# Kernel optimization log

Hardware: AMD Instinct MI355X
Metric: run time of the kernel (lower is better)

Reference implementation:

```python
"""Bidirectional hybrid encoder trunk: DEPTH post-norm (DeepNorm) layers.

Each layer:
  z = x @ w_in  (single combined input projection, columns partitioned into
      [attention q | k | v | RG-LRU input | RG-LRU gelu gate | merge gate attn | merge gate rnn])
  branch A: banded-block sliding-window GQA (|i-j| <= 128) with partial rotary
            (first quarter of head dims, theta 5e5) and a learned per-head sink logit
  branch B: bidirectional RG-LRU (Griffin recurrent block): per-direction short
            width-4 depthwise conv (causal forward / anti-causal backward) and
            per-direction RG-LRU, directions summed, times gelu gate branch
  merge   : m = sigmoid(g_a) * (A @ w_proj_attn) + sigmoid(g_r) * (B @ w_proj_rnn)
  x <- LN(alpha * x + m @ w_out)
  channel mixer: GeGLU MLP with centred width-3 depthwise conv on the gate branch
  per-layer embedding: sigmoid(x @ w_ple_gate) * (p[i] @ w_ple)
  x <- LN(alpha * x + ffn(x) + ple)

Inputs: x (BATCH, SEQ, D_MODEL), p (DEPTH, BATCH, SEQ, 256), weights stacked over DEPTH.
Output: (BATCH, SEQ, D_MODEL).
"""
import jax, jax.numpy as jnp
from jax import lax
import numpy as np

D_MODEL = 1024
BATCH = 8
SEQ = 2048
DEPTH = 4

N_HEADS = 8
N_KV_HEADS = 2
HEAD_DIM = 128
Q_GROUP = N_HEADS // N_KV_HEADS
WINDOW = 128
BLOCK = 128
ROPE_THETA = 500000.0
ROPE_DIM = HEAD_DIM // 4
D_RNN = D_MODEL
N_RNN_BLOCKS = 4
RNN_BLOCK_W = D_RNN // N_RNN_BLOCKS
RNN_CONV_W = 4
RG_C = 8.0
D_FF = 3 * D_MODEL
FFN_CONV_W = 3
D_PLE = 256
LN_EPS = 1e-5
DN_ALPHA = (2 * DEPTH) ** 0.25
DN_BETA = (8 * DEPTH) ** -0.25

Q_WIDTH = N_HEADS * HEAD_DIM
KV_WIDTH = N_KV_HEADS * HEAD_DIM
IN_SIZES = (Q_WIDTH, KV_WIDTH, KV_WIDTH, D_RNN, D_RNN, D_MODEL, D_MODEL)
D_IN = sum(IN_SIZES)


def layer_norm(x, g, b):
    xf = x.astype(jnp.float32)
    mu = jnp.mean(xf, axis=-1, keepdims=True)
    var = jnp.mean(jnp.square(xf - mu), axis=-1, keepdims=True)
    y = (xf - mu) * lax.rsqrt(var + LN_EPS) * g.astype(jnp.float32) + b.astype(jnp.float32)
    return y.astype(x.dtype)


def rope_tables(seq_len, dtype):
    pos = jnp.arange(seq_len, dtype=jnp.float32)
    inv = ROPE_THETA ** (-jnp.arange(0, ROPE_DIM, 2, dtype=jnp.float32) / ROPE_DIM)
    ang = pos[:, None] * inv[None, :]
    return jnp.cos(ang).astype(dtype), jnp.sin(ang).astype(dtype)


def partial_rope(x, cos, sin):
    half = ROPE_DIM // 2
    x1, x2, rest = x[..., :half], x[..., half:ROPE_DIM], x[..., ROPE_DIM:]
    c = cos[None, :, None, :]
    s = sin[None, :, None, :]
    return jnp.concatenate([x1 * c - x2 * s, x2 * c + x1 * s, rest], axis=-1)


def band_blocks(t):
    bsz, s = t.shape[:2]
    nb = s // BLOCK
    tp = jnp.pad(t, ((0, 0), (BLOCK, BLOCK), (0, 0), (0, 0)))
    tb = tp.reshape(bsz, nb + 2, BLOCK, *t.shape[2:])
    return jnp.concatenate([tb[:, :-2], tb[:, 1:-1], tb[:, 2:]], axis=2)


def local_attention(q, k, v, sink):
    bsz, s = q.shape[:2]
    nb = s // BLOCK
    qb = q.reshape(bsz, nb, BLOCK, N_KV_HEADS, Q_GROUP, HEAD_DIM)
    kb = band_blocks(k)
    vb = band_blocks(v)
    logits = jnp.einsum('bnqhgd,bnkhd->bnhgqk', qb, kb,
                        preferred_element_type=jnp.float32) * (HEAD_DIM ** -0.5)
    qi = jnp.arange(BLOCK)[:, None]
    kj = jnp.arange(3 * BLOCK)[None, :]
    band = jnp.abs(kj - BLOCK - qi) <= WINDOW
    kpos = jnp.arange(nb)[:, None] * BLOCK - BLOCK + jnp.arange(3 * BLOCK)[None, :]
    in_range = (kpos >= 0) & (kpos < s)
    valid = band[None] & in_range[:, None, :]
    logits = jnp.where(valid[None, :, None, None], logits, -1e30)
    sink_col = jnp.broadcast_to(
        sink.astype(jnp.float32).reshape(1, 1, N_KV_HEADS, Q_GROUP, 1, 1),
        logits.shape[:-1] + (1,))
    probs = jax.nn.softmax(jnp.concatenate([logits, sink_col], axis=-1), axis=-1)[..., :-1]
    out = jnp.einsum('bnhgqk,bnkhd->bnqhgd', probs.astype(v.dtype), vb)
    return out.reshape(bsz, s, Q_WIDTH)


def directional_conv(x, w, b, reverse):
    kw = w.shape[0]
    s = x.shape[1]
    if reverse:
        xp = jnp.pad(x, ((0, 0), (0, kw - 1), (0, 0)))
        y = sum(w[k] * xp[:, k:k + s] for k in range(kw))
    else:
        xp = jnp.pad(x, ((0, 0), (kw - 1, 0), (0, 0)))
        y = sum(w[k] * xp[:, kw - 1 - k:kw - 1 - k + s] for k in range(kw))
    return y + b


def centred_conv(x, w, b):
    kw = w.shape[0]
    s = x.shape[1]
    pad = (kw - 1) // 2
    xp = jnp.pad(x, ((0, 0), (pad, pad), (0, 0)))
    return sum(w[k] * xp[:, k:k + s] for k in range(kw)) + b


def rg_lru(x, w_a, b_a, w_x, b_x, lam, reverse):
    bsz, s, c = x.shape
    xb = x.reshape(bsz, s, N_RNN_BLOCKS, RNN_BLOCK_W)
    gate_a = jax.nn.sigmoid(jnp.einsum('bsnc,ncd->bsnd', xb, w_a).reshape(bsz, s, c) + b_a)
    gate_x = jax.nn.sigmoid(jnp.einsum('bsnc,ncd->bsnd', xb, w_x).reshape(bsz, s, c) + b_x)
    log_a = -RG_C * gate_a.astype(jnp.float32) * jax.nn.softplus(-lam.astype(jnp.float32))
    a = jnp.exp(log_a)
    mult = jnp.sqrt(-jnp.expm1(2.0 * log_a))
    start = jnp.arange(s) == (s - 1 if reverse else 0)
    mult = jnp.where(start[None, :, None], 1.0, mult)
    u = x.astype(jnp.float32) * gate_x.astype(jnp.float32) * mult

    def combine(left, right):
        a_l, b_l = left
        a_r, b_r = right
        return a_l * a_r, a_r * b_l + b_r

    _, h = lax.associative_scan(combine, (a, u), reverse=reverse, axis=1)
    return h.astype(x.dtype)


def setup_inputs(seed: int = 0) -> dict:
    key = jax.random.key(seed)
    ks = jax.random.split(key, 32)
    f32 = jnp.float32
    L = DEPTH

    def nrm(k, shape, scale):
        return jax.random.normal(k, shape, f32) * scale

    rad = jax.random.uniform(ks[10], (L, 2, D_RNN), f32, 0.9, 0.999)
    return {
        "x": jax.random.normal(ks[0], (BATCH, SEQ, D_MODEL), f32),
        "p": jax.random.normal(ks[1], (DEPTH, BATCH, SEQ, D_PLE), f32),
        "ln_in_g": 1.0 + nrm(ks[2], (D_MODEL,), 0.02),
        "ln_in_b": nrm(ks[3], (D_MODEL,), 0.02),
        "w_in": nrm(ks[4], (L, D_MODEL, D_IN), D_MODEL ** -0.5),
        "attn_sink": nrm(ks[5], (L, N_HEADS), 0.5),
        "rnn_conv_w": nrm(ks[6], (L, 2, RNN_CONV_W, D_RNN), RNN_CONV_W ** -0.5),
        "rnn_conv_b": nrm(ks[7], (L, 2, D_RNN), 0.02),
        "rg_w_a": nrm(ks[8], (L, 2, N_RNN_BLOCKS, RNN_BLOCK_W, RNN_BLOCK_W), RNN_BLOCK_W ** -0.5),
        "rg_b_a": nrm(ks[9], (L, 2, D_RNN), 0.02),
        "rg_w_x": nrm(ks[11], (L, 2, N_RNN_BLOCKS, RNN_BLOCK_W, RNN_BLOCK_W), RNN_BLOCK_W ** -0.5),
        "rg_b_x": nrm(ks[12], (L, 2, D_RNN), 0.02),
        "rg_lambda": jnp.log(rad) - jnp.log1p(-rad),
        "w_proj_attn": nrm(ks[13], (L, Q_WIDTH, D_MODEL), Q_WIDTH ** -0.5),
        "w_proj_rnn": nrm(ks[14], (L, D_RNN, D_MODEL), D_RNN ** -0.5),
        "w_out": nrm(ks[15], (L, D_MODEL, D_MODEL), DN_BETA * D_MODEL ** -0.5),
        "ln1_g": 1.0 + nrm(ks[16], (L, D_MODEL), 0.02),
        "ln1_b": nrm(ks[17], (L, D_MODEL), 0.02),
        "w_up": nrm(ks[18], (L, D_MODEL, 2 * D_FF), D_MODEL ** -0.5),
        "ffn_conv_w": nrm(ks[19], (L, FFN_CONV_W, D_FF), FFN_CONV_W ** -0.5),
        "ffn_conv_b": nrm(ks[20], (L, D_FF), 0.02),
        "w_down": nrm(ks[21], (L, D_FF, D_MODEL), DN_BETA * D_FF ** -0.5),
        "w_ple": nrm(ks[22], (L, D_PLE, D_MODEL), DN_BETA * D_PLE ** -0.5),
        "w_ple_gate": nrm(ks[23], (L, D_MODEL, D_MODEL), D_MODEL ** -0.5),
        "ln2_g": 1.0 + nrm(ks[24], (L, D_MODEL), 0.02),
        "ln2_b": nrm(ks[25], (L, D_MODEL), 0.02),
    }


def reference(x, p, ln_in_g, ln_in_b, w_in, attn_sink, rnn_conv_w, rnn_conv_b,
              rg_w_a, rg_b_a, rg_w_x, rg_b_x, rg_lambda, w_proj_attn, w_proj_rnn,
              w_out, ln1_g, ln1_b, w_up, ffn_conv_w, ffn_conv_b, w_down,
              w_ple, w_ple_gate, ln2_g, ln2_b):
    bsz, s, _ = x.shape
    cos, sin = rope_tables(s, x.dtype)
    split_points = np.cumsum(IN_SIZES)[:-1].tolist()
    h = layer_norm(x, ln_in_g, ln_in_b)
    for i in range(DEPTH):
        z = h @ w_in[i]
        q, k, v, xr, yr, ga, gr = jnp.split(z, split_points, axis=-1)
        q = partial_rope(q.reshape(bsz, s, N_HEADS, HEAD_DIM), cos, sin)
        k = partial_rope(k.reshape(bsz, s, N_KV_HEADS, HEAD_DIM), cos, sin)
        v = v.reshape(bsz, s, N_KV_HEADS, HEAD_DIM)
        attn = local_attention(q, k, v, attn_sink[i])

        xf = directional_conv(xr, rnn_conv_w[i, 0], rnn_conv_b[i, 0], False)
        xb = directional_conv(xr, rnn_conv_w[i, 1], rnn_conv_b[i, 1], True)
        hr = (rg_lru(xf, rg_w_a[i, 0], rg_b_a[i, 0], rg_w_x[i, 0], rg_b_x[i, 0], rg_lambda[i, 0], False)
              + rg_lru(xb, rg_w_a[i, 1], rg_b_a[i, 1], rg_w_x[i, 1], rg_b_x[i, 1], rg_lambda[i, 1], True))
        rnn = hr * jax.nn.gelu(yr)

        merged = (jax.nn.sigmoid(ga) * (attn @ w_proj_attn[i])
                  + jax.nn.sigmoid(gr) * (rnn @ w_proj_rnn[i]))
        h = layer_norm(DN_ALPHA * h + merged @ w_out[i], ln1_g[i], ln1_b[i])

        gate, val = jnp.split(h @ w_up[i], 2, axis=-1)
        gate = centred_conv(gate, ffn_conv_w[i], ffn_conv_b[i])
        ffn = (jax.nn.gelu(gate) * val) @ w_down[i]
        ple = jax.nn.sigmoid(h @ w_ple_gate[i]) * (p[i] @ w_ple[i])
        h = layer_norm(DN_ALPHA * h + ffn + ple, ln2_g[i], ln2_b[i])
    return h
```

## Files before the change

### kernel.hip

```cpp
#include <hip/hip_runtime.h>
#include <hip/hip_cooperative_groups.h>
#include <cstdio>
#include <cstdint>
namespace cg = cooperative_groups;

#define LAS __attribute__((address_space(3)))
#define DI __device__ __forceinline__
typedef unsigned short bf16;
typedef short bf16x8 __attribute__((ext_vector_type(8)));
typedef float f32x4 __attribute__((ext_vector_type(4)));
typedef float f32x16 __attribute__((ext_vector_type(16)));
typedef unsigned u32x4 __attribute__((ext_vector_type(4)));
typedef unsigned u32x2 __attribute__((ext_vector_type(2)));
typedef __bf16 bf16x2_t __attribute__((ext_vector_type(2)));
typedef float f32x2_t __attribute__((ext_vector_type(2)));

constexpr int BATCH = 8, SEQ = 2048, D = 1024, DEPTH = 4, M = BATCH * SEQ;
constexpr int NH = 8, NKV = 2, HD = 128, DIN = 5632, DFF = 3072, DPLE = 256;
constexpr float LN_EPS = 1e-5f;
constexpr float DN_ALPHA = 1.6817928305074290f;
constexpr float LOG2E = 1.4426950408889634f;
constexpr float QSCALE = 0.08838834764831845f * LOG2E;

constexpr size_t MiB = 1u << 20;
constexpr size_t WS_ROPE = 0;
constexpr size_t WS_BAR = 512 * 1024;
constexpr size_t WS_W = 1 * MiB;
constexpr size_t W_IN = 0, W_G = W_IN + (size_t)DIN * D, W_PA = W_G + 8 * 512 * 256, W_PR = W_PA + (size_t)D * D, W_O = W_PR + (size_t)D * 2 * D,
                 W_UP = W_O + (size_t)D * D, W_DN = W_UP + (size_t)2 * DFF * D, W_PLE = W_DN + (size_t)D * DFF, W_PG = W_PLE + (size_t)D * DPLE, W_END = W_PG + (size_t)D * D;
static_assert(W_END * 2 <= 42 * MiB, "weights");
constexpr size_t WS_PB = WS_W + 42 * MiB;
constexpr size_t WS_HB = WS_PB + 8 * MiB;
constexpr size_t WS_Z = WS_HB + 32 * MiB;
constexpr size_t WS_ATT = WS_Z + 176 * MiB;
constexpr size_t WS_XFB = WS_ATT + 32 * MiB;
constexpr size_t WS_EXTRA = WS_XFB + 64 * MiB;
constexpr size_t WS_END = WS_EXTRA + 64 * MiB;
static_assert(WS_END <= 440 * MiB, "ws");
constexpr size_t Z_Q = 0, Z_K = (size_t)M * 1024, Z_V = (size_t)M * 1280, Z_XR = (size_t)M * 1536, Z_GY = (size_t)M * 2560, Z_SA = (size_t)M * 3584, Z_SR = (size_t)M * 4608;

constexpr int LDS_BYTES = 139264;
// ... 93 lines not shown
        for (int t = 0; t < nt; t += 2) {
            const bool last = (t == nt - 2);
            const char* a1 = cA + (size_t)(t + 1) * kstep;
            const char* a2 = last ? nA : cA + (size_t)(t + 2) * kstep; const char* b2 = last ? nB : cB + (size_t)(t + 2) * kstep;
            const char* a3 = a2 + kstep; const char* b3 = b2 + kstep;
            PG8_LDB(B0, 0, 0); PG8_LDB(B1, 0, 1); PG8_SCHED; PG8_LDA(At, 0, 0); PG8_STAGE(PG8_SA(1, 1), a1 + hstepA, voffA);
            PG8_WAIT_V(8); PG8_WAIT_L(0); PG8_BAR; PG8_MMA(0, 0, At, B0); PG8_MMA(0, 1, At, B1); PG8_BAR; PG8_SCHED;
            PG8_LDA(At, 0, 1); PG8_STAGE(PG8_SB(0, 0), b2, voffB); PG8_STAGE(PG8_SB(0, 1), b2 + hstepB, voffB); PG8_STAGE(PG8_SA(0, 0), a2, voffA);
            PG8_WAIT_V(8); PG8_WAIT_L(0); PG8_BAR; PG8_MMA(1, 0, At, B0); PG8_MMA(1, 1, At, B1); PG8_BAR; PG8_SCHED;
            PG8_LDB(B0, 1, 0); PG8_LDB(B1, 1, 1); PG8_SCHED; PG8_LDA(At, 1, 0); PG8_STAGE(PG8_SA(0, 1), a2 + hstepA, voffA);
            PG8_WAIT_V(8); PG8_WAIT_L(0); PG8_BAR; PG8_MMA(0, 0, At, B0); PG8_MMA(0, 1, At, B1); PG8_BAR; PG8_SCHED;
            PG8_LDA(At, 1, 1); PG8_STAGE(PG8_SB(1, 0), b3, voffB); PG8_STAGE(PG8_SB(1, 1), b3 + hstepB, voffB); PG8_STAGE(PG8_SA(1, 0), a3, voffA);
            PG8_WAIT_V(8); PG8_WAIT_L(0); PG8_BAR; PG8_MMA(1, 0, At, B0); PG8_MMA(1, 1, At, B1); PG8_BAR; PG8_SCHED;
        }
        if (wr == 0) PG8_BAR;
        E(acc, cur, wr, wc, fr, fq);
        if (!has_next) break;
#pragma unroll
        for (int a = 0; a < 2; ++a)
#pragma unroll
            for (int b = 0; b < 2; ++b)
#pragma unroll
                for (int m = 0; m < 4; ++m)
#pragma unroll
                    for (int n = 0; n < 2; ++n) acc[a][b][m][n] = (f32x4){0.f, 0.f, 0.f, 0.f};
        cur = nxt; cA = nA; cB = nB; ++ui;
        if (wr == 1) PG8_BAR;
    }
    PG8_WAIT_V(0);
    PG8_BAR;
    PG8_SCHED;
#undef PG8_SA
#undef PG8_SB
#undef PG8_STAGE
#undef PG8_LDA
#undef PG8_LDB
#undef PG8_MMA
#undef PG8_WAIT_V
#undef PG8_WAIT_L
#undef PG8_BAR
#undef PG8_SCHED
}
}
using pg8::Unit;
typedef f32x4 AccT[2][2][4][2];
#define EPI_ARGS const f32x4 (&acc)[2][2][4][2], const Unit& u, int wr, int wc, int fr, int fq
#define EPI_FOR_ROWS _Pragma("unroll") for (int ai = 0; ai < 2; ++ai) _Pragma("unroll") for (int m = 0; m < 4; ++m)
#define EPI_ROW (u.pm * 256 + ai * 128 + wr * 64 + m * 16 + fr)
#define EPI_V8(bj) { acc[ai][bj][m][0][0], acc[ai][bj][m][0][1], acc[ai][bj][m][0][2], acc[ai][bj][m][0][3], acc[ai][bj][m][1][0], acc[ai][bj][m][1][1], acc[ai][bj][m][1][2], acc[ai][bj][m][1][3] }

struct EpiIn {
    bf16* Z; const float* rope;
    DI void operator()(EPI_ARGS) const {
        const int pn = u.pn; size_t base; int ldc, colt, mode;
        if (pn < 4) { base = Z_Q; ldc = 1024; colt = pn * 256; mode = 0; }
        else if (pn == 4) { base = Z_K; ldc = 256; colt = 0; mode = 0; }
        else if (pn == 5) { base = Z_V; ldc = 256; colt = 0; mode = 1; }
        else { const int arr = (pn - 6) >> 2; base = (size_t)M * (1536 + 1024 * arr); ldc = 1024; colt = ((pn - 6) & 3) * 256; mode = arr == 0 ? 1 : (arr == 1 ? 2 : 3); }
        const float qs = pn < 4 ? QSCALE : 1.f;
        const bool rope_w = (mode == 0) && (wc == 0);
        EPI_FOR_ROWS {
            const int row = EPI_ROW;
            bf16* rowp = Z + base + (size_t)row * ldc + colt + wc * 32 + 8 * fq;
            f32x4 cs[4];
            if (rope_w) { const f32x4* rp = (const f32x4*)(rope + ((row & (SEQ - 1)) * 16 + 8 * (fq & 1)) * 2);
#pragma unroll
// ... 10 lines not shown
#pragma unroll
                    for (int e = 0; e < 8; ++e) v[e] *= qs;
                } else if (mode == 2) {
#pragma unroll
                    for (int e = 0; e < 8; ++e) v[e] = gelu_t(v[e]);
                } else if (mode == 3) {
#pragma unroll
                    for (int e = 0; e < 8; ++e) v[e] = sigm(v[e]);
                }
                *(u32x4*)(rowp + bj * 128) = pack8(v);
            }
        }
    }
};
struct EpiGate {
    const bf16* XFB; bf16* LA; bf16* U; const float* b_a; const float* b_x; const float* lam;
    DI void operator()(EPI_ARGS) const {
        const int dir = u.g >> 2, blk = u.g & 3;
        const int ch0 = blk * 256 + u.pn * 128 + wc * 32 + 8 * fq;
        float ba[8], bx[8], cl[8];
#pragma unroll
        for (int e = 0; e < 8; ++e) { ba[e] = b_a[dir * 1024 + ch0 + e]; bx[e] = b_x[dir * 1024 + ch0 + e];
            const float l = lam[dir * 1024 + ch0 + e]; cl[e] = -8.f * __builtin_amdgcn_logf(1.f + __builtin_amdgcn_exp2f(-LOG2E * l)); }
        EPI_FOR_ROWS {
            const int row = EPI_ROW; const int t = row & (SEQ - 1);
            const bool start = dir ? (t == SEQ - 1) : (t == 0);
            const size_t off = ((size_t)dir * M + row) * 1024 + ch0;
            float x[8]; unpack8(*(const u32x4*)(XFB + off), x);
            const float va[8] = EPI_V8(0); const float vx[8] = EPI_V8(1);
            float la[8], uu[8];
#pragma unroll
            for (int e = 0; e < 8; ++e) { const float ra = sigm(va[e] + ba[e]), gx = sigm(vx[e] + bx[e]); la[e] = ra * cl[e];
                const float mult = start ? 1.f : __builtin_amdgcn_sqrtf(fmaxf(1.f - __builtin_amdgcn_exp2f(2.f * la[e]), 0.f)); uu[e] = x[e] * gx * mult; }
            *(u32x4*)(LA + off) = pack8(la); *(u32x4*)(U + off) = pack8(uu);
            __builtin_amdgcn_sched_barrier(0);
        }
    }
};
enum { EP_PA = 0, EP_PR, EP_OUT, EP_PLE1, EP_PLE2, EP_DOWN, EP_UP };
template <int MODE> struct EpiX {
    float* F;
    float* TR;
    const bf16* S;
    bf16* O;
    DI void operator()(EPI_ARGS) const {
        EPI_FOR_ROWS {
            const int row = EPI_ROW;
#pragma unroll
            for (int bj = 0; bj < 2; ++bj) {
                const int col = u.pn * 256 + bj * 128 + wc * 32 + 8 * fq;
                float v[8] = EPI_V8(bj);
                if constexpr (MODE == EP_UP) { *(u32x4*)(O + (size_t)row * (2 * DFF) + col) = pack8(v); }
                else {
                    const size_t off = (size_t)row * 1024 + col;
                    if constexpr (MODE == EP_PA) { float s[8]; unpack8(*(const u32x4*)(S + off), s);
// ... 6 lines not shown
                        *(f32x4*)(F + off + 4) = (f32x4){DN_ALPHA * t1[0] + v[4], DN_ALPHA * t1[1] + v[5], DN_ALPHA * t1[2] + v[6], DN_ALPHA * t1[3] + v[7]}; }
                    if constexpr (MODE == EP_PLE1) { *(f32x4*)(F + off) = (f32x4){v[0], v[1], v[2], v[3]}; *(f32x4*)(F + off + 4) = (f32x4){v[4], v[5], v[6], v[7]}; }
                    if constexpr (MODE == EP_PLE2) { const f32x4 p0 = *(const f32x4*)(F + off), p1 = *(const f32x4*)(F + off + 4); const f32x4 t0 = *(const f32x4*)(TR + off), t1 = *(const f32x4*)(TR + off + 4);
                        *(f32x4*)(TR + off) = (f32x4){DN_ALPHA * t0[0] + sigm(v[0]) * p0[0], DN_ALPHA * t0[1] + sigm(v[1]) * p0[1], DN_ALPHA * t0[2] + sigm(v[2]) * p0[2], DN_ALPHA * t0[3] + sigm(v[3]) * p0[3]};
                        *(f32x4*)(TR + off + 4) = (f32x4){DN_ALPHA * t1[0] + sigm(v[4]) * p1[0], DN_ALPHA * t1[1] + sigm(v[5]) * p1[1], DN_ALPHA * t1[2] + sigm(v[6]) * p1[2], DN_ALPHA * t1[3] + sigm(v[7]) * p1[3]}; }
                    if constexpr (MODE == EP_DOWN) { const f32x4 t0 = *(const f32x4*)(F + off), t1 = *(const f32x4*)(F + off + 4);
                        *(f32x4*)(F + off) = (f32x4){t0[0] + v[0], t0[1] + v[1], t0[2] + v[2], t0[3] + v[3]}; *(f32x4*)(F + off + 4) = (f32x4){t1[0] + v[4], t1[1] + v[5], t1[2] + v[6], t1[3] + v[7]}; }
                }
            }
            if constexpr (MODE == EP_PLE2 || MODE == EP_PR) __builtin_amdgcn_sched_barrier(0);
            else if constexpr (MODE != EP_UP && MODE != EP_PLE1) { if (m & 1) __builtin_amdgcn_sched_barrier(0); }
        }
    }
};

DI float dpp_ror1(float v) { return __int_as_float(__builtin_amdgcn_update_dpp(0, __float_as_int(v), 0x121, 0xf, 0xf, false)); }
DI float dpp_ror15(float v) { return __int_as_float(__builtin_amdgcn_update_dpp(0, __float_as_int(v), 0x12F, 0xf, 0xf, false)); }
constexpr size_t SIDE_STRIDE = 3 * DFF;
struct EpiUpG {
    bf16* ACT; float* SIDE; const float* fw; const float* fb; LAS float* xch;
    DI void operator()(EPI_ARGS) const {
        const int ch0 = u.pn * 128 + wc * 32 + 8 * fq;
        float w0[8], w1[8], w2[8], bb[8];
        { const f32x4 a0 = *(const f32x4*)(fw + ch0), a1 = *(const f32x4*)(fw + ch0 + 4), b0 = *(const f32x4*)(fw + DFF + ch0), b1 = *(const f32x4*)(fw + DFF + ch0 + 4),
                      c0 = *(const f32x4*)(fw + 2 * DFF + ch0), c1 = *(const f32x4*)(fw + 2 * DFF + ch0 + 4), d0 = *(const f32x4*)(fb + ch0), d1 = *(const f32x4*)(fb + ch0 + 4);
#pragma unroll
          for (int e = 0; e < 4; ++e) { w0[e] = a0[e]; w0[e + 4] = a1[e]; w1[e] = b0[e]; w1[e + 4] = b1[e]; w2[e] = c0[e]; w2[e + 4] = c1[e]; bb[e] = d0[e]; bb[e + 4] = d1[e]; } }
#pragma unroll
        for (int ai = 0; ai < 2; ++ai) { const int gi = 2 * ai + wr;
            if (fr == 0) { LAS float* p = xch + ((gi * 4 + wc) * 2 + 0) * 32 + 8 * fq; *(LAS f32x4*)p = acc[ai][0][0][0]; *(LAS f32x4*)(p + 4) = acc[ai][0][0][1]; }
            if (fr == 15) { LAS float* p = xch + ((gi * 4 + wc) * 2 + 1) * 32 + 8 * fq; *(LAS f32x4*)p = acc[ai][0][3][0]; *(LAS f32x4*)(p + 4) = acc[ai][0][3][1]; } }
        LDS_WAIT(); __builtin_amdgcn_s_barrier(); asm volatile("" ::: "memory");
        const bool seq_first = (u.pm & 7) == 0, seq_last = (u.pm & 7) == 7;
#pragma unroll
// ... 70 lines not shown
    const int k0 = 64 * kb, n0 = 32 * nb;
#pragma unroll 8
    for (int i = 0; i < 32; ++i) { const int kk = 2 * i + (lane >> 5); scr[kk * 33 + (lane & 31)] = W[(size_t)(k0 + kk) * N + n0 + (lane & 31)]; }
    LDS_WAIT(); asm volatile("" ::: "memory");
    const int c = lane & 7;
#pragma unroll
    for (int j = 0; j < 4; ++j) { const int n = (lane >> 3) + 8 * j; const LAS float* s = scr + (8 * c) * 33 + n;
        u32x4 o; o.x = pk2(s[0 * 33], s[1 * 33]); o.y = pk2(s[2 * 33], s[3 * 33]); o.z = pk2(s[4 * 33], s[5 * 33]); o.w = pk2(s[6 * 33], s[7 * 33]);
        const int nn = n0 + n; const int row = rowmode == 0 ? nn : ((nn >> 7) * 256 + (rowmode - 1) * 128 + (nn & 127));
        *(u32x4*)(WT + (size_t)row * ldt + k0 + 8 * c) = o; if (dup) *(u32x4*)(WT + (size_t)row * ldt + 1024 + k0 + 8 * c) = o; }
    LDS_WAIT(); asm volatile("" ::: "memory");
}
struct InPtrs { const float* in[26]; };
typedef const __attribute__((address_space(4))) unsigned char* kptr_t;
#define INP(i) (*(const float* const __attribute__((address_space(4)))*)(kp + 8 * (i)))
DI void convert_layer(kptr_t kp, unsigned char* ws, int l, LAS unsigned char* lds, int gw, int NGW, int wave, int lane) {
    LAS float* scr = (LAS float*)(lds + wave * 8448);
    bf16* Wb = (bf16*)(ws + WS_W);
    constexpr int I_IN = 16 * 176, I_G = 32, I_SQ = 16 * 32, I_UP = 16 * 192, I_DN = 48 * 32, I_PLE = 4 * 32;
    constexpr int NIT = I_IN + 16 * I_G + 3 * I_SQ + I_UP + I_DN + I_PLE + I_SQ;
    for (int it = gw; it < NIT; it += NGW) {
        int r = it;
        if (r < I_IN) { tr_item(INP(4) + (size_t)l * D * DIN, DIN, Wb + W_IN, D, 0, 0, scr, r / 176, r % 176, lane); continue; } r -= I_IN;
        if (r < 8 * I_G) { const int g = r / I_G, q = r % I_G; tr_item(INP(8) + ((size_t)l * 8 + g) * 65536, 256, Wb + W_G + (size_t)g * 512 * 256, 256, 1, 0, scr, q / 8, q % 8, lane); continue; } r -= 8 * I_G;
        if (r < 8 * I_G) { const int g = r / I_G, q = r % I_G; tr_item(INP(10) + ((size_t)l * 8 + g) * 65536, 256, Wb + W_G + (size_t)g * 512 * 256, 256, 2, 0, scr, q / 8, q % 8, lane); continue; } r -= 8 * I_G;
        if (r < I_SQ) { tr_item(INP(13) + (size_t)l * D * D, D, Wb + W_PA, D, 0, 0, scr, r / 32, r % 32, lane); continue; } r -= I_SQ;
        if (r < I_SQ) { tr_item(INP(14) + (size_t)l * D * D, D, Wb + W_PR, 2 * D, 0, 1, scr, r / 32, r % 32, lane); continue; } r -= I_SQ;
        if (r < I_SQ) { tr_item(INP(15) + (size_t)l * D * D, D, Wb + W_O, D, 0, 0, scr, r / 32, r % 32, lane); continue; } r -= I_SQ;
        if (r < I_UP) { const int kb = r / 192, nb = r % 192, hf = nb >= 96;
            tr_item(INP(18) + (size_t)l * D * 2 * DFF + hf * DFF, 2 * DFF, Wb + W_UP, D, 1 + hf, 0, scr, kb, nb - hf * 96, lane); continue; } r -= I_UP;
        if (r < I_DN) { tr_item(INP(21) + (size_t)l * DFF * D, D, Wb + W_DN, DFF, 0, 0, scr, r / 32, r % 32, lane); continue; } r -= I_DN;
        if (r < I_PLE) { tr_item(INP(22) + (size_t)l * DPLE * D, D, Wb + W_PLE, DPLE, 0, 0, scr, r / 32, r % 32, lane); continue; } r -= I_PLE;
        tr_item(INP(23) + (size_t)l * D * D, D, Wb + W_PG, D, 0, 0, scr, r / 32, r % 32, lane);
    }
    const float* P = INP(1) + (size_t)l * M * DPLE; bf16* PB = (bf16*)(ws + WS_PB);
    for (size_t i = (size_t)gw * 64 + lane; i < (size_t)M * DPLE / 8; i += (size_t)NGW * 64) {
        const f32x4 a = ((const f32x4*)P)[2 * i], b = ((const f32x4*)P)[2 * i + 1];
        ((u32x4*)PB)[i] = (u32x4){pk2(a.x, a.y), pk2(a.z, a.w), pk2(b.x, b.y), pk2(b.z, b.w)};
    }
}
DI void rope_table(float* rope, int gtid, int nthr) {
    for (int i = gtid; i < SEQ * 16; i += nthr) {
        const int pos = i >> 4, j = i & 15;
        const float inv = exp2f(-(float)j * (18.931568569324174f / 16.0f));
        const float ang = (float)pos * inv;
        const double rev = (double)ang * 0.15915494309189535; const float fr = (float)(rev - floor(rev));
        rope[2 * i] = __builtin_amdgcn_cosf(fr); rope[2 * i + 1] = __builtin_amdgcn_sinf(fr);
    }
}
DI void conv_phase(const int wid_s, const bf16* xr, bf16* XFB, const float* cw, const float* cb, int c, int G) {
    const int tid = get_tid(wid_s); const int cg8 = (tid & 127) * 8, sub = tid >> 7;
    for (int it = c; it < M / 32; it += G) {
        const int r0 = it * 32 + sub * 8; const int t0 = r0 & (SEQ - 1);
// ... 213 lines not shown
            __builtin_amdgcn_fence(__ATOMIC_ACQUIRE, "agent");
            asm volatile("s_waitcnt vmcnt(0)" ::: "memory");
        }
    }
    __syncthreads();
}

struct Args { InPtrs I; float* out; unsigned char* ws; int ph_lo, ph_hi; };
#ifndef ONLY
#define ONLY -1
#endif
#define CASE_ON(n) if constexpr (ONLY < 0 || ONLY == (n))
#ifndef PROBE_K
#define PROBE_K -1
#endif
constexpr int PH_PER_LAYER = 11 + (PROBE_K >= 0 ? 1 : 0), N_PHASES = 1 + DEPTH * PH_PER_LAYER;

__global__ void __launch_bounds__(512, 2) fwd_kernel(Args args) {
    extern __shared__ __attribute__((aligned(16))) unsigned char lds_raw[];
    LAS unsigned char* lds = (LAS unsigned char*)lds_raw;
    cg::grid_group grid = cg::this_grid();
    const int wid_s = __builtin_amdgcn_readfirstlane((int)threadIdx.x >> 6);
    XcdBarrier bar;
    {
        const int tid0 = get_tid(wid_s);
        unsigned* barw = (unsigned*)(args.ws + WS_BAR);
        volatile LAS unsigned* st = (volatile LAS unsigned*)(lds + 131072 + 64);
        if (blockIdx.x == 0) for (int i = tid0; i < XCD_BAR_WORDS; i += 512) __hip_atomic_store(barw + i, 0u, __ATOMIC_RELAXED, __HIP_MEMORY_SCOPE_AGENT);
        if (tid0 < 2) st[tid0] = 0u;
        __syncthreads();
        grid.sync();
        bar = xcd_barrier_post(barw, st, tid0);
    }
    for (int ph = args.ph_lo; ph < args.ph_hi; ++ph) {
        kptr_t kp = (kptr_t)__builtin_amdgcn_kernarg_segment_ptr(); asm volatile("" : "+s"(kp));
        float* trunk = *(float* const __attribute__((address_space(4)))*)(kp + 208);
        unsigned char* ws = *(unsigned char* const __attribute__((address_space(4)))*)(kp + 216);
        const int wave = wid_s;
        int G = gridDim.x, c = blockIdx.x; asm volatile("" : "+s"(G), "+s"(c));
        const int gw = c * 8 + wave, NGW = G * 8;
        float* rope = (float*)(ws + WS_ROPE);
        bf16* Wb = (bf16*)(ws + WS_W); bf16* PB = (bf16*)(ws + WS_PB); bf16* HB = (bf16*)(ws + WS_HB); bf16* Z = (bf16*)(ws + WS_Z);
        bf16* ATT = (bf16*)(ws + WS_ATT); bf16* XFB = (bf16*)(ws + WS_XFB); bf16* UB = (bf16*)(ws + WS_EXTRA); float* T = (float*)(ws + WS_EXTRA);
        bf16* LAb = Z; bf16* HG = XFB; bf16* ACT = Z; float* SIDE = (float*)(ws + WS_ATT);
        if (ph > args.ph_lo) { xcd_barrier(bar, get_tid(wid_s));
#ifdef PROBE_SYNC2
            xcd_barrier(bar, get_tid(wid_s));
#endif
        }
        if (ph == 0) { CASE_ON(100) {
            const int tid = get_tid(wid_s), lane = tid & 63;
            convert_layer(kp, ws, 0, lds, gw, NGW, wave, lane);
            ln_rows(INP(0), trunk, HB, INP(2), INP(3), gw, NGW, lane);
            rope_table(rope, c * 512 + tid, G * 512); }
            continue;
        }
        const int l = (ph - 1) / PH_PER_LAYER; int k = (ph - 1) % PH_PER_LAYER; if (PROBE_K >= 0 && k == 11) k = PROBE_K;
        switch (k) {
        case 0: CASE_ON(0) {
            pg8::TileOrder S; S.init(M, DIN, G, c, HB, D, Wb + W_IN, D);
            EpiIn E{Z, rope};
            pg8::gemm_phase(lds, wid_s, D, D, S, E);
        } break;
        case 1: CASE_ON(1) {
            attn_phase(wid_s, lds, Z + Z_Q, Z + Z_K, Z + Z_V, ATT, INP(5) + l * NH, c, G);
            conv_phase(wid_s, Z + Z_XR, XFB, INP(6) + (size_t)l * 2 * 4 * D, INP(7) + (size_t)l * 2 * D, c, G);
        } break;
        case 2: CASE_ON(2) {
            pg8::GateOrder S{G, c, (const char*)XFB, (const char*)(Wb + W_G)};
            EpiGate E{XFB, LAb, UB, INP(9) + (size_t)l * 2 * D, INP(11) + (size_t)l * 2 * D, INP(12) + (size_t)l * 2 * D};
            pg8::gemm_phase(lds, wid_s, 256, 1024, S, E);
        } break;
        case 3: CASE_ON(3) {
            scan_phase(wid_s, lds, LAb, UB, Z + Z_GY, HG, c, G);
        } break;
        case 4: CASE_ON(4) {
#if !defined(SUB) || SUB==0
            { pg8::TileOrder S; S.init(M, D, G, c, ATT, D, Wb + W_PA, D); EpiX<EP_PA> E{T, nullptr, Z + Z_SA, nullptr}; pg8::gemm_phase(lds, wid_s, D, D, S, E); }
#endif
#if !defined(SUB) || SUB==1
            { pg8::TileOrder S; S.init(M, D, G, c, HG, 2 * D, Wb + W_PR, 2 * D); EpiX<EP_PR> E{T, nullptr, Z + Z_SR, HB}; pg8::gemm_phase(lds, wid_s, 2 * D, 2 * D, S, E); }
#endif
        } break;
        case 5: CASE_ON(5) {
            pg8::TileOrder S; S.init(M, D, G, c, HB, D, Wb + W_O, D); EpiX<EP_OUT> E{trunk, nullptr, nullptr, nullptr}; pg8::gemm_phase(lds, wid_s, D, D, S, E);
        } break;
        case 6: CASE_ON(6) {
            const int lane = get_tid(wid_s) & 63;
            ln_rows(trunk, trunk, HB, INP(16) + (size_t)l * D, INP(17) + (size_t)l * D, gw, NGW, lane);
        } break;
        case 7: CASE_ON(7) {
            pg8::TileOrder S; S.init(M, 2 * DFF, G, c, HB, D, Wb + W_UP, D);
            EpiUpG E{ACT, SIDE, INP(19) + (size_t)l * 3 * DFF, INP(20) + (size_t)l * DFF, (LAS float*)(lds + 131072 + 1024)};
            pg8::gemm_phase(lds, wid_s, D, D, S, E);
        } break;
        case 8: CASE_ON(8) {
            geglu_fix(wid_s, ACT, SIDE, INP(19) + (size_t)l * 3 * DFF, INP(20) + (size_t)l * DFF, c, G);
            { pg8::TileOrder S; S.init(M, D, G, c, PB, DPLE, Wb + W_PLE, DPLE); EpiX<EP_PLE1> E{T, nullptr, nullptr, nullptr}; pg8::gemm_phase(lds, wid_s, DPLE, DPLE, S, E); }
            { pg8::TileOrder S; S.init(M, D, G, c, HB, D, Wb + W_PG, D); EpiX<EP_PLE2> E{T, trunk, nullptr, nullptr}; pg8::gemm_phase(lds, wid_s, D, D, S, E); }
        } break;
        case 9: CASE_ON(9) {
            pg8::TileOrder S; S.init(M, D, G, c, ACT, DFF, Wb + W_DN, DFF); EpiX<EP_DOWN> E{trunk, nullptr, nullptr, nullptr}; pg8::gemm_phase(lds, wid_s, DFF, DFF, S, E);
        } break;
        case 10: CASE_ON(10) {
            const int lane = get_tid(wid_s) & 63;
            ln_rows(trunk, trunk, HB, INP(24) + (size_t)l * D, INP(25) + (size_t)l * D, gw, NGW, lane);
            if (l + 1 < DEPTH) convert_layer(kp, ws, l + 1, lds, gw, NGW, wave, lane);
        } break;
        }
    }
}

extern "C" void kernel_launch(void* const* d_in, const int* in_sizes, int n_in, void* d_out, int out_size, void* d_ws, size_t ws_size, hipStream_t stream) {
    static int grid = 0;
    if (grid == 0) {
        if (n_in != 26 || out_size != M * D || ws_size < WS_END) { fprintf(stderr, "kernel_launch: unexpected sizes n_in %d out %d ws %zu\n", n_in, out_size, ws_size); grid = -1; return; }
        int dev = 0, cus = 0, per_cu = 0;
        hipGetDevice(&dev); hipDeviceGetAttribute(&cus, hipDeviceAttributeMultiprocessorCount, dev);
        if (hipFuncSetAttribute((const void*)fwd_kernel, hipFuncAttributeMaxDynamicSharedMemorySize, LDS_BYTES) != hipSuccess) { fprintf(stderr, "kernel_launch: hipFuncSetAttribute failed\n"); grid = -1; return; }
        hipOccupancyMaxActiveBlocksPerMultiprocessor(&per_cu, (const void*)fwd_kernel, 512, LDS_BYTES);
        (void)hipGetLastError();
        if (per_cu < 1) per_cu = 1;
        grid = cus * 1;
        if (grid > 256) grid = 256;
        fprintf(stderr, "kernel_launch: cus %d per_cu %d grid %d ws %zu\n", cus, per_cu, grid, ws_size);
    }
    if (grid < 0) return;
    Args a{};
    for (int i = 0; i < 26; ++i) a.I.in[i] = (const float*)d_in[i];
    a.out = (float*)d_out; a.ws = (unsigned char*)d_ws; a.ph_lo = 0; a.ph_hi = N_PHASES;
    void* kargs[] = {&a};
    hipError_t e = hipLaunchCooperativeKernel((const void*)fwd_kernel, dim3(grid), dim3(512), kargs, LDS_BYTES, stream);
    if (e != hipSuccess) fprintf(stderr, "kernel_launch: cooperative launch failed: %s\n", hipGetErrorString(e));
}
```

Baseline: 4.419 ms.

## Fuse LayerNorm into out/down GEMM epilogues and spread weight conversion across phases

Replaces the two standalone LayerNorm phases with an after-drain GEMM epilogue. Each of the four 256-column tiles of a row block writes partial sum and sum-of-squares to global slots, spins on a per-row-block counter, then normalizes and writes trunk and the bf16 copy. This removes two grid-wide barriers and two full trunk re-reads per layer. It also splits the next-layer weight conversion into chunks placed after other phases to hide it. In exchange it requires exactly 256 co-resident workgroups, relies on an intra-phase spin wait, and computes variance as E[x²]−mean² instead of the two-pass form.

```diff
diff --git a/kernel.hip b/kernel.hip
--- a/kernel.hip
+++ b/kernel.hip
@@ -25,6 +25,8 @@
 constexpr size_t MiB = 1u << 20;
 constexpr size_t WS_ROPE = 0;
 constexpr size_t WS_BAR = 512 * 1024;
+constexpr size_t WS_CNT = 512 * 1024 + 65536;
+constexpr int CNT_WORDS = 8 * 64 * 16;
 constexpr size_t WS_W = 1 * MiB;
 constexpr size_t W_IN = 0, W_G = W_IN + (size_t)DIN * D, W_PA = W_G + 8 * 512 * 256, W_PR = W_PA + (size_t)D * D, W_O = W_PR + (size_t)D * 2 * D,
                  W_UP = W_O + (size_t)D * D, W_DN = W_UP + (size_t)2 * DFF * D, W_PLE = W_DN + (size_t)D * DFF, W_PG = W_PLE + (size_t)D * DPLE, W_END = W_PG + (size_t)D * D;
@@ -148,7 +150,7 @@
             PG8_WAIT_V(8); PG8_WAIT_L(0); PG8_BAR; PG8_MMA(1, 0, At, B0); PG8_MMA(1, 1, At, B1); PG8_BAR; PG8_SCHED;
         }
         if (wr == 0) PG8_BAR;
-        E(acc, cur, wr, wc, fr, fq);
+        if constexpr (!Epi::AFTER_DRAIN) E(acc, cur, wr, wc, fr, fq);
         if (!has_next) break;
 #pragma unroll
         for (int a = 0; a < 2; ++a)
@@ -164,6 +166,7 @@
     PG8_WAIT_V(0);
     PG8_BAR;
     PG8_SCHED;
+    if constexpr (Epi::AFTER_DRAIN) E.fused(acc, cur, wr, wc, fr, fq, lds, tid);
 #undef PG8_SA
 #undef PG8_SB
 #undef PG8_STAGE
@@ -184,6 +187,7 @@
 #define EPI_V8(bj) { acc[ai][bj][m][0][0], acc[ai][bj][m][0][1], acc[ai][bj][m][0][2], acc[ai][bj][m][0][3], acc[ai][bj][m][1][0], acc[ai][bj][m][1][1], acc[ai][bj][m][1][2], acc[ai][bj][m][1][3] }
 
 struct EpiIn {
+    static constexpr bool AFTER_DRAIN = false;
     bf16* Z; const float* rope;
     DI void operator()(EPI_ARGS) const {
         const int pn = u.pn; size_t base; int ldc, colt, mode;
@@ -224,6 +228,7 @@
     }
 };
 struct EpiGate {
+    static constexpr bool AFTER_DRAIN = false;
     const bf16* XFB; bf16* LA; bf16* U; const float* b_a; const float* b_x; const float* lam;
     DI void operator()(EPI_ARGS) const {
         const int dir = u.g >> 2, blk = u.g & 3;
@@ -249,6 +254,7 @@
 };
 enum { EP_PA = 0, EP_PR, EP_OUT, EP_PLE1, EP_PLE2, EP_DOWN, EP_UP };
 template <int MODE> struct EpiX {
+    static constexpr bool AFTER_DRAIN = false;
     float* F;
     float* TR;
     const bf16* S;
@@ -285,10 +291,65 @@
     }
 };
 
+struct EpiLn {
+    static constexpr bool AFTER_DRAIN = true;
+    float* trunk; bf16* HB; const float* g; const float* bt; unsigned long long* X; unsigned* cnt; float scale;
+    DI void operator()(EPI_ARGS) const {}
+    DI void fused(f32x4 (&acc)[2][2][4][2], const Unit& u, int wr, int wc, int fr, int fq, LAS unsigned char* lds, int tid) const {
+        LAS f32x2_t* P = (LAS f32x2_t*)lds;
+        LAS f32x2_t* Sst = (LAS f32x2_t*)(lds + 8192);
+        const int lane = fq * 16 + fr;
+        const int col0 = u.pn * 256 + wc * 32 + 8 * fq;
+        EPI_FOR_ROWS {
+            const int row = EPI_ROW; float s1 = 0.f, s2 = 0.f;
+#pragma unroll
+            for (int bj = 0; bj < 2; ++bj) { const float* tp = trunk + (size_t)row * 1024 + col0 + bj * 128;
+#pragma unroll
+                for (int n = 0; n < 2; ++n) { const f32x4 t = *(const f32x4*)(tp + 4 * n); f32x4 y = acc[ai][bj][m][n] + scale * t; acc[ai][bj][m][n] = y;
+                    s1 += (y[0] + y[1]) + (y[2] + y[3]); s2 += (y[0] * y[0] + y[1] * y[1]) + (y[2] * y[2] + y[3] * y[3]); } }
+            s1 += shx(s1, 16, lane); s2 += shx(s2, 16, lane); s1 += shx(s1, 32, lane); s2 += shx(s2, 32, lane);
+            if (fq == 0) P[(ai * 128 + wr * 64 + m * 16 + fr) * 4 + wc] = (f32x2_t){s1, s2};
+            if (m & 1) __builtin_amdgcn_sched_barrier(0);
+        }
+        LDS_WAIT(); __builtin_amdgcn_s_barrier(); asm volatile("" ::: "memory");
+        unsigned long long* slot = X + ((size_t)u.pm * 256 + (tid & 255)) * 4;
+        if (tid < 256) { const f32x2_t a = P[tid * 4 + 0], b = P[tid * 4 + 1], c2 = P[tid * 4 + 2], d = P[tid * 4 + 3];
+            const float t1 = (a.x + b.x) + (c2.x + d.x), t2 = (a.y + b.y) + (c2.y + d.y);
+            __hip_atomic_store(slot + u.pn, ((unsigned long long)__float_as_uint(t2) << 32) | __float_as_uint(t1), __ATOMIC_RELAXED, __HIP_MEMORY_SCOPE_AGENT); }
+        asm volatile("s_waitcnt vmcnt(0)" ::: "memory"); __builtin_amdgcn_s_barrier(); asm volatile("" ::: "memory");
+        if (tid == 0) {
+            __hip_atomic_fetch_add(cnt + u.pm * 16, 1u, __ATOMIC_RELAXED, __HIP_MEMORY_SCOPE_AGENT);
+            unsigned sp = 0; while (__hip_atomic_load(cnt + u.pm * 16, __ATOMIC_RELAXED, __HIP_MEMORY_SCOPE_AGENT) < 4u) { __builtin_amdgcn_s_sleep(1); if (++sp > (1u << 22)) break; }
+            __builtin_amdgcn_fence(__ATOMIC_ACQUIRE, "agent"); asm volatile("s_waitcnt vmcnt(0)" ::: "memory");
+        }
+        __builtin_amdgcn_s_barrier(); asm volatile("" ::: "memory");
+        if (tid < 256) { float t1 = 0.f, t2 = 0.f;
+#pragma unroll
+            for (int j = 0; j < 4; ++j) { const unsigned long long v = __hip_atomic_load(slot + j, __ATOMIC_RELAXED, __HIP_MEMORY_SCOPE_AGENT); t1 += __uint_as_float((unsigned)v); t2 += __uint_as_float((unsigned)(v >> 32)); }
+            const float mean = t1 * (1.f / D), var = fmaxf(t2 * (1.f / D) - mean * mean, 0.f);
+            Sst[tid] = (f32x2_t){mean, __builtin_amdgcn_rsqf(var + LN_EPS)}; }
+        LDS_WAIT(); __builtin_amdgcn_s_barrier(); asm volatile("" ::: "memory");
+        f32x4 gg[2][2], bb[2][2];
+#pragma unroll
+        for (int bj = 0; bj < 2; ++bj)
+#pragma unroll
+            for (int n = 0; n < 2; ++n) { gg[bj][n] = *(const f32x4*)(g + col0 + bj * 128 + 4 * n); bb[bj][n] = *(const f32x4*)(bt + col0 + bj * 128 + 4 * n); }
+        EPI_FOR_ROWS {
+            const int row = EPI_ROW; const f32x2_t st = Sst[ai * 128 + wr * 64 + m * 16 + fr];
+#pragma unroll
+            for (int bj = 0; bj < 2; ++bj) { const size_t off = (size_t)row * 1024 + col0 + bj * 128;
+                const f32x4 o0 = (acc[ai][bj][m][0] - st.x) * st.y * gg[bj][0] + bb[bj][0], o1 = (acc[ai][bj][m][1] - st.x) * st.y * gg[bj][1] + bb[bj][1];
+                *(f32x4*)(trunk + off) = o0; *(f32x4*)(trunk + off + 4) = o1;
+                *(u32x4*)(HB + off) = (u32x4){pk2(o0[0], o0[1]), pk2(o0[2], o0[3]), pk2(o1[0], o1[1]), pk2(o1[2], o1[3])}; }
+            if (m & 1) __builtin_amdgcn_sched_barrier(0);
+        }
+    }
+};
 DI float dpp_ror1(float v) { return __int_as_float(__builtin_amdgcn_update_dpp(0, __float_as_int(v), 0x121, 0xf, 0xf, false)); }
 DI float dpp_ror15(float v) { return __int_as_float(__builtin_amdgcn_update_dpp(0, __float_as_int(v), 0x12F, 0xf, 0xf, false)); }
 constexpr size_t SIDE_STRIDE = 3 * DFF;
 struct EpiUpG {
+    static constexpr bool AFTER_DRAIN = false;
     bf16* ACT; float* SIDE; const float* fw; const float* fb; LAS float* xch;
     DI void operator()(EPI_ARGS) const {
         const int ch0 = u.pn * 128 + wc * 32 + 8 * fq;
@@ -389,29 +450,27 @@
 struct InPtrs { const float* in[26]; };
 typedef const __attribute__((address_space(4))) unsigned char* kptr_t;
 #define INP(i) (*(const float* const __attribute__((address_space(4)))*)(kp + 8 * (i)))
-DI void convert_layer(kptr_t kp, unsigned char* ws, int l, LAS unsigned char* lds, int gw, int NGW, int wave, int lane) {
+enum { CJ_IN = 1, CJ_G = 2, CJ_PA = 4, CJ_PR = 8, CJ_O = 16, CJ_UP = 32, CJ_DN = 64, CJ_PLE = 128, CJ_PG = 256, CJ_P = 512, CJ_ALL = 1023 };
+DI void convert_layer(kptr_t kp, unsigned char* ws, int l, int mask, LAS unsigned char* lds, int gw, int NGW, int wave, int lane) {
     LAS float* scr = (LAS float*)(lds + wave * 8448);
     bf16* Wb = (bf16*)(ws + WS_W);
-    constexpr int I_IN = 16 * 176, I_G = 32, I_SQ = 16 * 32, I_UP = 16 * 192, I_DN = 48 * 32, I_PLE = 4 * 32;
-    constexpr int NIT = I_IN + 16 * I_G + 3 * I_SQ + I_UP + I_DN + I_PLE + I_SQ;
-    for (int it = gw; it < NIT; it += NGW) {
-        int r = it;
-        if (r < I_IN) { tr_item(INP(4) + (size_t)l * D * DIN, DIN, Wb + W_IN, D, 0, 0, scr, r / 176, r % 176, lane); continue; } r -= I_IN;
-        if (r < 8 * I_G) { const int g = r / I_G, q = r % I_G; tr_item(INP(8) + ((size_t)l * 8 + g) * 65536, 256, Wb + W_G + (size_t)g * 512 * 256, 256, 1, 0, scr, q / 8, q % 8, lane); continue; } r -= 8 * I_G;
-        if (r < 8 * I_G) { const int g = r / I_G, q = r % I_G; tr_item(INP(10) + ((size_t)l * 8 + g) * 65536, 256, Wb + W_G + (size_t)g * 512 * 256, 256, 2, 0, scr, q / 8, q % 8, lane); continue; } r -= 8 * I_G;
-        if (r < I_SQ) { tr_item(INP(13) + (size_t)l * D * D, D, Wb + W_PA, D, 0, 0, scr, r / 32, r % 32, lane); continue; } r -= I_SQ;
-        if (r < I_SQ) { tr_item(INP(14) + (size_t)l * D * D, D, Wb + W_PR, 2 * D, 0, 1, scr, r / 32, r % 32, lane); continue; } r -= I_SQ;
-        if (r < I_SQ) { tr_item(INP(15) + (size_t)l * D * D, D, Wb + W_O, D, 0, 0, scr, r / 32, r % 32, lane); continue; } r -= I_SQ;
-        if (r < I_UP) { const int kb = r / 192, nb = r % 192, hf = nb >= 96;
-            tr_item(INP(18) + (size_t)l * D * 2 * DFF + hf * DFF, 2 * DFF, Wb + W_UP, D, 1 + hf, 0, scr, kb, nb - hf * 96, lane); continue; } r -= I_UP;
-        if (r < I_DN) { tr_item(INP(21) + (size_t)l * DFF * D, D, Wb + W_DN, DFF, 0, 0, scr, r / 32, r % 32, lane); continue; } r -= I_DN;
-        if (r < I_PLE) { tr_item(INP(22) + (size_t)l * DPLE * D, D, Wb + W_PLE, DPLE, 0, 0, scr, r / 32, r % 32, lane); continue; } r -= I_PLE;
-        tr_item(INP(23) + (size_t)l * D * D, D, Wb + W_PG, D, 0, 0, scr, r / 32, r % 32, lane);
-    }
-    const float* P = INP(1) + (size_t)l * M * DPLE; bf16* PB = (bf16*)(ws + WS_PB);
-    for (size_t i = (size_t)gw * 64 + lane; i < (size_t)M * DPLE / 8; i += (size_t)NGW * 64) {
-        const f32x4 a = ((const f32x4*)P)[2 * i], b = ((const f32x4*)P)[2 * i + 1];
-        ((u32x4*)PB)[i] = (u32x4){pk2(a.x, a.y), pk2(a.z, a.w), pk2(b.x, b.y), pk2(b.z, b.w)};
+    if (mask & CJ_IN) for (int r = gw; r < 16 * 176; r += NGW) tr_item(INP(4) + (size_t)l * D * DIN, DIN, Wb + W_IN, D, 0, 0, scr, r / 176, r % 176, lane);
+    if (mask & CJ_G) for (int r = gw; r < 512; r += NGW) { const int x = r >> 8, rr = r & 255, g = rr >> 5, q = rr & 31;
+        tr_item(INP(x ? 10 : 8) + ((size_t)l * 8 + g) * 65536, 256, Wb + W_G + (size_t)g * 512 * 256, 256, 1 + x, 0, scr, q / 8, q % 8, lane); }
+    if (mask & CJ_PA) for (int r = gw; r < 512; r += NGW) tr_item(INP(13) + (size_t)l * D * D, D, Wb + W_PA, D, 0, 0, scr, r / 32, r % 32, lane);
+    if (mask & CJ_PR) for (int r = gw; r < 512; r += NGW) tr_item(INP(14) + (size_t)l * D * D, D, Wb + W_PR, 2 * D, 0, 1, scr, r / 32, r % 32, lane);
+    if (mask & CJ_O) for (int r = gw; r < 512; r += NGW) tr_item(INP(15) + (size_t)l * D * D, D, Wb + W_O, D, 0, 0, scr, r / 32, r % 32, lane);
+    if (mask & CJ_UP) for (int r = gw; r < 16 * 192; r += NGW) { const int kb = r / 192, nb = r % 192, hf = nb >= 96;
+        tr_item(INP(18) + (size_t)l * D * 2 * DFF + hf * DFF, 2 * DFF, Wb + W_UP, D, 1 + hf, 0, scr, kb, nb - hf * 96, lane); }
+    if (mask & CJ_DN) for (int r = gw; r < 48 * 32; r += NGW) tr_item(INP(21) + (size_t)l * DFF * D, D, Wb + W_DN, DFF, 0, 0, scr, r / 32, r % 32, lane);
+    if (mask & CJ_PLE) for (int r = gw; r < 4 * 32; r += NGW) tr_item(INP(22) + (size_t)l * DPLE * D, D, Wb + W_PLE, DPLE, 0, 0, scr, r / 32, r % 32, lane);
+    if (mask & CJ_PG) for (int r = gw; r < 512; r += NGW) tr_item(INP(23) + (size_t)l * D * D, D, Wb + W_PG, D, 0, 0, scr, r / 32, r % 32, lane);
+    if (mask & CJ_P) {
+        const float* P = INP(1) + (size_t)l * M * DPLE; bf16* PB = (bf16*)(ws + WS_PB);
+        for (size_t i = (size_t)gw * 64 + lane; i < (size_t)M * DPLE / 8; i += (size_t)NGW * 64) {
+            const f32x4 a = ((const f32x4*)P)[2 * i], b = ((const f32x4*)P)[2 * i + 1];
+            ((u32x4*)PB)[i] = (u32x4){pk2(a.x, a.y), pk2(a.z, a.w), pk2(b.x, b.y), pk2(b.z, b.w)};
+        }
     }
 }
 DI void rope_table(float* rope, int gtid, int nthr) {
@@ -655,7 +714,7 @@
 #ifndef PROBE_K
 #define PROBE_K -1
 #endif
-constexpr int PH_PER_LAYER = 11 + (PROBE_K >= 0 ? 1 : 0), N_PHASES = 1 + DEPTH * PH_PER_LAYER;
+constexpr int PH_PER_LAYER = 9 + (PROBE_K >= 0 ? 1 : 0), N_PHASES = 1 + DEPTH * PH_PER_LAYER;
 
 __global__ void __launch_bounds__(512, 2) fwd_kernel(Args args) {
     extern __shared__ __attribute__((aligned(16))) unsigned char lds_raw[];
@@ -667,7 +726,8 @@
         const int tid0 = get_tid(wid_s);
         unsigned* barw = (unsigned*)(args.ws + WS_BAR);
         volatile LAS unsigned* st = (volatile LAS unsigned*)(lds + 131072 + 64);
-        if (blockIdx.x == 0) for (int i = tid0; i < XCD_BAR_WORDS; i += 512) __hip_atomic_store(barw + i, 0u, __ATOMIC_RELAXED, __HIP_MEMORY_SCOPE_AGENT);
+        if (blockIdx.x == 0) { for (int i = tid0; i < XCD_BAR_WORDS; i += 512) __hip_atomic_store(barw + i, 0u, __ATOMIC_RELAXED, __HIP_MEMORY_SCOPE_AGENT);
+            unsigned* cw = (unsigned*)(args.ws + WS_CNT); for (int i = tid0; i < CNT_WORDS; i += 512) __hip_atomic_store(cw + i, 0u, __ATOMIC_RELAXED, __HIP_MEMORY_SCOPE_AGENT); }
         if (tid0 < 2) st[tid0] = 0u;
         __syncthreads();
         grid.sync();
@@ -691,12 +751,12 @@
         }
         if (ph == 0) { CASE_ON(100) {
             const int tid = get_tid(wid_s), lane = tid & 63;
-            convert_layer(kp, ws, 0, lds, gw, NGW, wave, lane);
+            convert_layer(kp, ws, 0, CJ_ALL, lds, gw, NGW, wave, lane);
             ln_rows(INP(0), trunk, HB, INP(2), INP(3), gw, NGW, lane);
             rope_table(rope, c * 512 + tid, G * 512); }
             continue;
         }
-        const int l = (ph - 1) / PH_PER_LAYER; int k = (ph - 1) % PH_PER_LAYER; if (PROBE_K >= 0 && k == 11) k = PROBE_K;
+        const int l = (ph - 1) / PH_PER_LAYER; int k = (ph - 1) % PH_PER_LAYER; if (PROBE_K >= 0 && k == 9) k = PROBE_K;
         switch (k) {
         case 0: CASE_ON(0) {
             pg8::TileOrder S; S.init(M, DIN, G, c, HB, D, Wb + W_IN, D);
@@ -706,6 +766,10 @@
         case 1: CASE_ON(1) {
             attn_phase(wid_s, lds, Z + Z_Q, Z + Z_K, Z + Z_V, ATT, INP(5) + l * NH, c, G);
             conv_phase(wid_s, Z + Z_XR, XFB, INP(6) + (size_t)l * 2 * 4 * D, INP(7) + (size_t)l * 2 * D, c, G);
+            __syncthreads();
+            const int lane = get_tid(wid_s) & 63;
+            if (l > 0) convert_layer(kp, ws, l, CJ_DN, lds, gw, NGW, wave, lane);
+            if (l + 1 < DEPTH) convert_layer(kp, ws, l + 1, CJ_IN, lds, gw, NGW, wave, lane);
         } break;
         case 2: CASE_ON(2) {
             pg8::GateOrder S{G, c, (const char*)XFB, (const char*)(Wb + W_G)};
@@ -714,39 +778,35 @@
         } break;
         case 3: CASE_ON(3) {
             scan_phase(wid_s, lds, LAb, UB, Z + Z_GY, HG, c, G);
+            __syncthreads();
+            if (l + 1 < DEPTH) convert_layer(kp, ws, l + 1, CJ_G, lds, gw, NGW, wave, get_tid(wid_s) & 63);
         } break;
         case 4: CASE_ON(4) {
-#if !defined(SUB) || SUB==0
             { pg8::TileOrder S; S.init(M, D, G, c, ATT, D, Wb + W_PA, D); EpiX<EP_PA> E{T, nullptr, Z + Z_SA, nullptr}; pg8::gemm_phase(lds, wid_s, D, D, S, E); }
-#endif
-#if !defined(SUB) || SUB==1
             { pg8::TileOrder S; S.init(M, D, G, c, HG, 2 * D, Wb + W_PR, 2 * D); EpiX<EP_PR> E{T, nullptr, Z + Z_SR, HB}; pg8::gemm_phase(lds, wid_s, 2 * D, 2 * D, S, E); }
-#endif
         } break;
         case 5: CASE_ON(5) {
-            pg8::TileOrder S; S.init(M, D, G, c, HB, D, Wb + W_O, D); EpiX<EP_OUT> E{trunk, nullptr, nullptr, nullptr}; pg8::gemm_phase(lds, wid_s, D, D, S, E);
+            pg8::TileOrder S; S.init(M, D, G, c, HB, D, Wb + W_O, D);
+            EpiLn E{trunk, HB, INP(16) + (size_t)l * D, INP(17) + (size_t)l * D, (unsigned long long*)(ws + WS_ATT + 16 * MiB), (unsigned*)(ws + WS_CNT) + (2 * l) * 1024, DN_ALPHA};
+            pg8::gemm_phase(lds, wid_s, D, D, S, E);
         } break;
         case 6: CASE_ON(6) {
-            const int lane = get_tid(wid_s) & 63;
-            ln_rows(trunk, trunk, HB, INP(16) + (size_t)l * D, INP(17) + (size_t)l * D, gw, NGW, lane);
-        } break;
-        case 7: CASE_ON(7) {
             pg8::TileOrder S; S.init(M, 2 * DFF, G, c, HB, D, Wb + W_UP, D);
             EpiUpG E{ACT, SIDE, INP(19) + (size_t)l * 3 * DFF, INP(20) + (size_t)l * DFF, (LAS float*)(lds + 131072 + 1024)};
             pg8::gemm_phase(lds, wid_s, D, D, S, E);
         } break;
-        case 8: CASE_ON(8) {
+        case 7: CASE_ON(7) {
             geglu_fix(wid_s, ACT, SIDE, INP(19) + (size_t)l * 3 * DFF, INP(20) + (size_t)l * DFF, c, G);
             { pg8::TileOrder S; S.init(M, D, G, c, PB, DPLE, Wb + W_PLE, DPLE); EpiX<EP_PLE1> E{T, nullptr, nullptr, nullptr}; pg8::gemm_phase(lds, wid_s, DPLE, DPLE, S, E); }
             { pg8::TileOrder S; S.init(M, D, G, c, HB, D, Wb + W_PG, D); EpiX<EP_PLE2> E{T, trunk, nullptr, nullptr}; pg8::gemm_phase(lds, wid_s, D, D, S, E); }
+            if (l + 1 < DEPTH) convert_layer(kp, ws, l + 1, CJ_PA | CJ_PR | CJ_O, lds, gw, NGW, wave, get_tid(wid_s) & 63);
         } break;
-        case 9: CASE_ON(9) {
-            pg8::TileOrder S; S.init(M, D, G, c, ACT, DFF, Wb + W_DN, DFF); EpiX<EP_DOWN> E{trunk, nullptr, nullptr, nullptr}; pg8::gemm_phase(lds, wid_s, DFF, DFF, S, E);
-        } break;
-        case 10: CASE_ON(10) {
-            const int lane = get_tid(wid_s) & 63;
-            ln_rows(trunk, trunk, HB, INP(24) + (size_t)l * D, INP(25) + (size_t)l * D, gw, NGW, lane);
-            if (l + 1 < DEPTH) convert_layer(kp, ws, l + 1, lds, gw, NGW, wave, lane);
+        case 8: CASE_ON(8) {
+            pg8::TileOrder S; S.init(M, D, G, c, ACT, DFF, Wb + W_DN, DFF);
+            EpiLn E{trunk, HB, INP(24) + (size_t)l * D, INP(25) + (size_t)l * D, (unsigned long long*)(ws + WS_ATT + 16 * MiB), (unsigned*)(ws + WS_CNT) + (2 * l + 1) * 1024, 1.f};
+            pg8::gemm_phase(lds, wid_s, DFF, DFF, S, E);
+            __syncthreads();
+            if (l + 1 < DEPTH) convert_layer(kp, ws, l + 1, CJ_UP | CJ_PLE | CJ_PG | CJ_P, lds, gw, NGW, wave, get_tid(wid_s) & 63);
         } break;
         }
     }
@@ -764,6 +824,7 @@
         if (per_cu < 1) per_cu = 1;
         grid = cus * 1;
         if (grid > 256) grid = 256;
+        if (grid != 256) { fprintf(stderr, "kernel_launch: needs a 256-CU device (one 256x256 unit per workgroup in the fused-LayerNorm phases)\n"); grid = -1; return; }
         fprintf(stderr, "kernel_launch: cus %d per_cu %d grid %d ws %zu\n", cus, per_cu, grid, ws_size);
     }
     if (grid < 0) return;
```

Result: no change. 4.416 ms (-0.1%).
